# Kernel tuning notes

Hardware: AMD Instinct MI355X
Metric: run time of the kernel (lower is better)

## Reference

```python
"""Two-layer conditioned hybrid decoder trunk.

Layer 0 (even): adaLN-modulated RMSNorm, then ONE combined input projection
whose columns are split between a short gated convolution mixer (A, 8 channel
groups of 64) and an HGRN2 gated linear recurrence with state expansion
(B, 4 heads, 128x128 state per head, chunkwise form). The two outputs are
concatenated and sent through ONE output projection, followed by a gated
residual add and an adaLN-modulated squared-ReLU MLP.
Layer 1 (odd): adaLN-modulated RMSNorm, gMLP-style chunked spatial gating
(C, 4 head groups, 128x128 causal position-mixing matrix per group), gated
residual add, squared-ReLU MLP. A final RMSNorm closes the trunk.

Inputs: x (BATCH, SEQ, D_MODEL) float32, c (BATCH, D_MODEL) float32, params.
Output: (BATCH, SEQ, D_MODEL).
"""
import jax, jax.numpy as jnp
from jax import lax
import numpy as np

D_MODEL = 1024
BATCH = 8
SEQ = 4096
DEPTH = 2

N_EVEN = (DEPTH + 1) // 2
N_ODD = DEPTH // 2
EPS = 1e-6
A_WIDTH = D_MODEL // 2
CONV_WIDTH = 3
B_WIDTH = D_MODEL // 2
HG_HEADS = 4
HG_DK = B_WIDTH // HG_HEADS
HG_DV = B_WIDTH // HG_HEADS
HG_CHUNK = 64
IN0_SIZES = (A_WIDTH, A_WIDTH, A_WIDTH, B_WIDTH, B_WIDTH, B_WIDTH, B_WIDTH)
IN0_COLS = sum(IN0_SIZES)
IN0_SPLITS = tuple(int(s) for s in np.cumsum(IN0_SIZES)[:-1])
GM_WIDTH = D_MODEL
GM_GROUPS = 4
GM_CHUNK = 128
D_FF = 4 * D_MODEL


def rmsnorm(x, g):
    xf = x.astype(jnp.float32)
    inv = lax.rsqrt(jnp.mean(xf * xf, axis=-1, keepdims=True) + EPS)
    return (xf * inv).astype(x.dtype) * g


def layernorm(x, g, b):
    xf = x.astype(jnp.float32)
    mu = jnp.mean(xf, axis=-1, keepdims=True)
    xc = xf - mu
    inv = lax.rsqrt(jnp.mean(xc * xc, axis=-1, keepdims=True) + EPS)
    return (xc * inv).astype(x.dtype) * g + b


def ada_modulation(c, w, b):
    m = jnp.einsum('bd,de->be', jax.nn.silu(c), w) + b
    return jnp.split(m[:, None, :], 6, axis=-1)


def short_conv_mixer(gate_b, gate_c, h, w_conv, b_conv):
    z = gate_c * h
    s = z.shape[1]
    zp = jnp.pad(z, ((0, 0), (CONV_WIDTH - 1, 0), (0, 0)))
    conv = b_conv
    for tap in range(CONV_WIDTH):
        conv = conv + zp[:, tap:tap + s, :] * w_conv[tap]
    return gate_b * conv


def hgrn2_mixer(q, f_logit, i, g, lower_bound, gain):
    f32 = jnp.float32
    bsz, s, _ = q.shape
    n_chunks = s // HG_CHUNK
    lb = lower_bound.astype(f32)
    f = lb + (1.0 - lb) * jax.nn.sigmoid(f_logit.astype(f32))
    log_f = jnp.log(f)
    k = 1.0 - f

    def to_chunks(t, d):
        return t.reshape(bsz, n_chunks, HG_CHUNK, HG_HEADS, d).transpose(1, 0, 3, 2, 4)

    qc = to_chunks(q.astype(f32), HG_DK)
    kc = to_chunks(k, HG_DK)
    lfc = to_chunks(log_f, HG_DK)
    vc = to_chunks(i.astype(f32), HG_DV)
    causal = jnp.tril(jnp.ones((HG_CHUNK, HG_CHUNK), dtype=bool))[:, :, None]

    def step(state, inp):
        qb, kb, lfb, vb = inp
        cum = jnp.cumsum(lfb, axis=2)
        o_inter = jnp.einsum('bhck,bhkv->bhcv', qb * jnp.exp(cum), state)
        diff = cum[:, :, :, None, :] - cum[:, :, None, :, :]
        decay = jnp.exp(jnp.where(causal, diff, -jnp.inf))
        scores = jnp.einsum('bhtk,bhtsk,bhsk->bhts', qb, decay, kb)
        o_intra = jnp.einsum('bhts,bhsv->bhtv', scores, vb)
        last = cum[:, :, -1:, :]
        k_dec = kb * jnp.exp(last - cum)
        new_state = (jnp.exp(last[:, :, 0, :])[..., None] * state
                     + jnp.einsum('bhck,bhcv->bhkv', k_dec, vb))
        return new_state, o_inter + o_intra

    s0 = jnp.zeros((bsz, HG_HEADS, HG_DK, HG_DV), f32)
    _, o = lax.scan(step, s0, (qc, kc, lfc, vc))
    o = o.transpose(1, 0, 3, 2, 4).reshape(bsz, s, HG_HEADS, HG_DV)
    o = o * lax.rsqrt(jnp.mean(o * o, axis=-1, keepdims=True) + EPS)
    o = o.reshape(bsz, s, HG_HEADS * HG_DV) * gain.astype(f32) * jax.nn.silu(g.astype(f32))
    return o.astype(q.dtype)


def spatial_gating_mixer(z, ln_g, ln_b, w_s, b_s):
    u, v = jnp.split(z, 2, axis=-1)
    v = layernorm(v, ln_g, ln_b)
    bsz, s, e = v.shape
    vc = v.reshape(bsz, s // GM_CHUNK, GM_CHUNK, GM_GROUPS, e // GM_GROUPS)
    mask = jnp.tril(jnp.ones((GM_CHUNK, GM_CHUNK), dtype=w_s.dtype))
    w = w_s * mask
    mixed = jnp.einsum('gts,bnsgd->bntgd', w, vc) + b_s.T[None, None, :, :, None]
    return u * mixed.reshape(bsz, s, e)


def setup_inputs(seed: int = 0) -> dict:
    key = jax.random.key(seed)
    ks = jax.random.split(key, 24)
    nrm = jax.random.normal
    D = D_MODEL
    inp = {}
    inp["x"] = nrm(ks[0], (BATCH, SEQ, D), jnp.float32)
    inp["c"] = nrm(ks[1], (BATCH, D), jnp.float32)
    inp["ada_w"] = nrm(ks[2], (DEPTH, D, 6 * D), jnp.float32) * D ** -0.5
    inp["ada_b"] = nrm(ks[3], (DEPTH, 6 * D), jnp.float32) * 0.02
    inp["norm_mix_g"] = 1.0 + 0.02 * nrm(ks[4], (DEPTH, D), jnp.float32)
    inp["norm_ffn_g"] = 1.0 + 0.02 * nrm(ks[5], (DEPTH, D), jnp.float32)
    inp["w_in0"] = nrm(ks[6], (N_EVEN, D, IN0_COLS), jnp.float32) * D ** -0.5
    inp["conv_w"] = nrm(ks[7], (N_EVEN, CONV_WIDTH, A_WIDTH), jnp.float32) * CONV_WIDTH ** -0.5
    inp["conv_b"] = 0.02 * nrm(ks[8], (N_EVEN, A_WIDTH), jnp.float32)
    inp["hg_lb"] = 0.5 * nrm(ks[9], (DEPTH + 1, B_WIDTH), jnp.float32)
    inp["hg_gain"] = 1.0 + 0.02 * nrm(ks[10], (N_EVEN, B_WIDTH), jnp.float32)
    inp["w_out0"] = nrm(ks[11], (N_EVEN, A_WIDTH + B_WIDTH, D), jnp.float32) * (A_WIDTH + B_WIDTH) ** -0.5
    inp["w_in1"] = nrm(ks[12], (N_ODD, D, 2 * GM_WIDTH), jnp.float32) * D ** -0.5
    inp["b_in1"] = 0.02 * nrm(ks[13], (N_ODD, 2 * GM_WIDTH), jnp.float32)
    inp["gm_ln_g"] = 1.0 + 0.02 * nrm(ks[14], (N_ODD, GM_WIDTH), jnp.float32)
    inp["gm_ln_b"] = 0.02 * nrm(ks[15], (N_ODD, GM_WIDTH), jnp.float32)
    inp["gm_ws"] = nrm(ks[16], (N_ODD, GM_GROUPS, GM_CHUNK, GM_CHUNK), jnp.float32) * GM_CHUNK ** -0.5
    inp["gm_bs"] = 1.0 + 0.02 * nrm(ks[17], (N_ODD, GM_GROUPS, GM_CHUNK), jnp.float32)
    inp["w_out1"] = nrm(ks[18], (N_ODD, GM_WIDTH, D), jnp.float32) * GM_WIDTH ** -0.5
    inp["w_ff1"] = nrm(ks[19], (DEPTH, D, D_FF), jnp.float32) * D ** -0.5
    inp["w_ff2"] = nrm(ks[20], (DEPTH, D_FF, D), jnp.float32) * D_FF ** -0.5
    inp["final_g"] = 1.0 + 0.02 * nrm(ks[21], (D,), jnp.float32)
    return inp


def reference(x, c, ada_w, ada_b, norm_mix_g, norm_ffn_g, w_in0, conv_w, conv_b,
              hg_lb, hg_gain, w_out0, w_in1, b_in1, gm_ln_g, gm_ln_b, gm_ws, gm_bs,
              w_out1, w_ff1, w_ff2, final_g):
    lower_bounds = jnp.cumsum(jax.nn.softmax(hg_lb.astype(jnp.float32), axis=0), axis=0)
    for layer in range(DEPTH):
        sh1, sc1, g1, sh2, sc2, g2 = ada_modulation(c, ada_w[layer], ada_b[layer])
        h = rmsnorm(x, norm_mix_g[layer]) * (1.0 + sc1) + sh1
        j = layer // 2
        if layer % 2 == 0:
            p = jnp.einsum('bsd,de->bse', h, w_in0[j])
            a_b, a_c, a_h, b_q, b_f, b_i, b_g = jnp.split(p, IN0_SPLITS, axis=-1)
            y_a = short_conv_mixer(a_b, a_c, a_h, conv_w[j], conv_b[j])
            y_b = hgrn2_mixer(b_q, b_f, b_i, b_g, lower_bounds[layer], hg_gain[j])
            y = jnp.einsum('bse,ed->bsd', jnp.concatenate([y_a, y_b], axis=-1), w_out0[j])
        else:
            z = jax.nn.gelu(jnp.einsum('bsd,de->bse', h, w_in1[j]) + b_in1[j])
            y = spatial_gating_mixer(z, gm_ln_g[j], gm_ln_b[j], gm_ws[j], gm_bs[j])
            y = jnp.einsum('bse,ed->bsd', y, w_out1[j])
        x = x + g1 * y
        h = rmsnorm(x, norm_ffn_g[layer]) * (1.0 + sc2) + sh2
        hid = jnp.square(jax.nn.relu(jnp.einsum('bsd,df->bsf', h, w_ff1[layer])))
        x = x + g2 * jnp.einsum('bsf,fd->bsd', hid, w_ff2[layer])
    return rmsnorm(x, final_g)
```

## Files before the change

### kernel.hip

```cpp
#include <hip/hip_runtime.h>
#include <hip/hip_cooperative_groups.h>
#include <cstdio>
#include <cstdint>
namespace cg = cooperative_groups;
namespace pg8 {
#define PG8_LAS __attribute__((address_space(3)))
typedef unsigned short bf16_t;
typedef short bf16x8 __attribute__((ext_vector_type(8)));
typedef float f32x4 __attribute__((ext_vector_type(4)));
typedef unsigned u32x4 __attribute__((ext_vector_type(4)));
constexpr int BM = 256, BK = 64, HALF = 128, HTB = HALF * BK * 2  , STAGE_BYTES = 8 * HTB, NXCD = 8, WGM = 8;

__host__ __device__ __forceinline__ int lds_byte(int r, int c) { const int st = (r >> 4) * 2 + (c >> 5), rr = r & 15, cc = c & 31, ob = rr * 64 + cc * 2; return st * 1024 + (ob ^ (((ob >> 9) & 1) << 5)); }
__host__ __device__ __forceinline__ void stage_rc(int b, int& R, int& C) { const int st = b / 1024, sb = b % 1024, swz = sb ^ (((sb >> 9) & 1) << 5); R = (st >> 1) * 16 + swz / 64; C = (st & 1) * 32 + (swz % 64) / 2; }
__host__ __device__ __forceinline__ int perm32(int rho) { const int n = rho >> 4, i = rho & 15; return 8 * (i >> 2) + 4 * n + (i & 3); }

struct Unit { int pm, pn; };
struct Gemm { const bf16_t* A; const bf16_t* Bt; int M, N, K; };

struct StaticOrder {
    int nM, nN, nwg, G, c;
    __host__ __device__ void init(int M, int N, int G_, int c_) { nM = M / BM; nN = N / BM; nwg = nM * nN; G = G_; c = c_; }
    __host__ __device__ bool next(int i, Unit& u) const {
        const long L = (long)i * G + c; if (L >= nwg) return false;
// ... 255 lines not shown
__device__ __forceinline__ unsigned pk2(float lo, float hi) { const f32x2_t v = {lo, hi}; const bf16x2_t b = __builtin_convertvector(v, bf16x2_t); return __builtin_bit_cast(unsigned, b); }
__device__ __forceinline__ unsigned short f2bf(float f) { return __builtin_bit_cast(unsigned short, (__bf16)f); }
__device__ __forceinline__ float wave_sum(float v) {
#pragma unroll
    for (int o = 1; o < 64; o <<= 1) v += __shfl_xor(v, o);
    return v;
}
__device__ __forceinline__ float sigmoidf_(float x) { return __builtin_amdgcn_rcpf(1.0f + __expf(-x)); }
__device__ __forceinline__ float siluf_(float x) { return x * sigmoidf_(x); }

__device__ __forceinline__ bf16x8 rowfrag(LAS const unsigned char* T, int pitchB, int r0, int k0, int fr, int fq) {
    return *(LAS const bf16x8*)(T + (r0 + fr) * pitchB + (k0 + 8 * fq) * 2);
}
typedef short v4i16_t __attribute__((ext_vector_type(4)));
__device__ __forceinline__ bf16x8 trfrag(LAS const unsigned char* T, int pitchB, int k0, int n0, int lane) {
    const int g = lane >> 4, q = (lane & 15) >> 2, pp = lane & 3;
    LAS const unsigned char* p0 = T + (k0 + 8 * g + q) * pitchB + (n0 + 4 * pp) * 2;
    const v4i16_t a = __builtin_amdgcn_ds_read_tr16_b64_v4i16((LAS v4i16_t*)p0);
    const v4i16_t b = __builtin_amdgcn_ds_read_tr16_b64_v4i16((LAS v4i16_t*)(p0 + 4 * pitchB));
    return (bf16x8){a.x, a.y, a.z, a.w, b.x, b.y, b.z, b.w};
}
#define MFMA16(a, b, c) __builtin_amdgcn_mfma_f32_16x16x32_bf16((a), (b), (c), 0, 0, 0)

#define XB_TMO      128
#define XB_XCNT(j)  (256  + 64 * (j))
#define XB_XSUB(j)  (1280 + 64 * (j))
#define XB_XGEN(j)  (2304 + 64 * (j))
#define XB_TOP      3328
#define XB_TOPGEN   3392
#define XCD_BAR_WORDS 3456
#define XB_SPIN_CAP (1u << 18)

__device__ __forceinline__ unsigned xb_ld(unsigned* p)              { return __hip_atomic_load(p, __ATOMIC_RELAXED, __HIP_MEMORY_SCOPE_AGENT); }
__device__ __forceinline__ unsigned xb_add(unsigned* p, unsigned v) { return __hip_atomic_fetch_add(p, v, __ATOMIC_RELAXED, __HIP_MEMORY_SCOPE_AGENT); }
__device__ __forceinline__ unsigned xb_xcc_id() { return (unsigned)__builtin_amdgcn_s_getreg((3 << 11) | 20) & 0xFu; }
#define XB_SPIN(cond, bar) do { unsigned _sp = 0; while (cond) { __builtin_amdgcn_s_sleep(1); \
    if ((++_sp & 255u) == 0u) { if (xb_ld(&(bar)[XB_TMO])) break; if (_sp > XB_SPIN_CAP) { atomicAdd(&(bar)[XB_TMO], 1u); break; } } } } while (0)

struct XcdBarrier {
    unsigned* bar; unsigned x;
    volatile LAS unsigned* st;
};

__device__ __forceinline__ XcdBarrier xcd_barrier_post(unsigned* bar, volatile LAS unsigned* st) {
    XcdBarrier b; b.bar = bar; b.x = xb_xcc_id(); b.st = st;
    if (threadIdx.x == 0) (void)xb_add(&bar[XB_XCNT(b.x)], 1u);
    return b;
}
__device__ __forceinline__ void xcd_barrier_complete(unsigned* bar, unsigned x, unsigned& nloc, unsigned& nx) {
    const unsigned G = gridDim.x * gridDim.y * gridDim.z;
    unsigned sum, cnt, mine, sp = 0u;
    for (;;) {
        sum = 0u; cnt = 0u; mine = 0u;
#pragma unroll
        for (unsigned j = 0; j < 16; ++j) { const unsigned c = xb_ld(&bar[XB_XCNT(j)]); sum += c; cnt += (c > 0u) ? 1u : 0u; mine = (j == x) ? c : mine; }
        if (sum == G) break;
        __builtin_amdgcn_s_sleep(1);
        if ((++sp & 255u) == 0u) { if (xb_ld(&bar[XB_TMO])) break; if (sp > XB_SPIN_CAP) { atomicAdd(&bar[XB_TMO], 1u); break; } }
    }
    nloc = mine > 0u ? mine : 1u; nx = cnt > 0u ? cnt : 1u;
}

__device__ __forceinline__ void xcd_barrier(const XcdBarrier& b) {
    asm volatile("s_waitcnt vmcnt(0)" ::: "memory");
    __syncthreads();
    if (threadIdx.x == 0) {
        unsigned* bar = b.bar;
        __builtin_amdgcn_s_waitcnt(0);
        unsigned nloc = b.st[0], nx = b.st[1];
        if (nloc == 0u) { xcd_barrier_complete(bar, b.x, nloc, nx); b.st[0] = nloc; b.st[1] = nx; }
        const unsigned old = xb_add(&bar[XB_XSUB(b.x)], 1u);
        const unsigned gen = old / nloc;
        if (old + 1u == (gen + 1u) * nloc) {
            __builtin_amdgcn_fence(__ATOMIC_RELEASE, "agent");
            asm volatile("s_waitcnt vmcnt(0)" ::: "memory");
            const unsigned og = xb_add(&bar[XB_TOP], 1u);
            const unsigned tg = og / nx;
            if (og + 1u == (tg + 1u) * nx) xb_add(&bar[XB_TOPGEN], 1u);
            else XB_SPIN(xb_ld(&bar[XB_TOPGEN]) == tg, bar);
            __builtin_amdgcn_fence(__ATOMIC_ACQUIRE, "agent");
            xb_add(&bar[XB_XGEN(b.x)], 1u);
            asm volatile("s_waitcnt vmcnt(0)" ::: "memory");
        } else {
            XB_SPIN(xb_ld(&bar[XB_XGEN(b.x)]) == gen, bar);
            __builtin_amdgcn_fence(__ATOMIC_ACQUIRE, "agent");
            asm volatile("s_waitcnt vmcnt(0)" ::: "memory");
        }
    }
    __syncthreads();
}

__device__ __forceinline__ void transpose_item(const float* W, int K, int N, bf16* WT, LAS float* scr, int item, int lane) {
    const int nblk = N / 32, kb = item / nblk, nb = item % nblk, k0 = 64 * kb, n0 = 32 * nb;
    float tv[32];
#pragma unroll
    for (int i = 0; i < 32; ++i) tv[i] = W[(size_t)(k0 + 2 * i + (lane >> 5)) * N + n0 + (lane & 31)];
#pragma unroll
    for (int i = 0; i < 32; ++i) scr[(2 * i + (lane >> 5)) * 33 + (lane & 31)] = tv[i];
    asm volatile("s_waitcnt lgkmcnt(0)" ::: "memory");
    const int c = lane & 7;
#pragma unroll
    for (int j = 0; j < 4; ++j) { const int n = (lane >> 3) + 8 * j; const LAS float* s = scr + (8 * c) * 33 + n;
        v4u o; o.x = pk2(s[0 * 33], s[1 * 33]); o.y = pk2(s[2 * 33], s[3 * 33]); o.z = pk2(s[4 * 33], s[5 * 33]); o.w = pk2(s[6 * 33], s[7 * 33]);
        *(v4u*)(WT + (size_t)(n0 + n) * K + k0 + 8 * c) = o; }
    asm volatile("s_waitcnt lgkmcnt(0)" ::: "memory");
}
__device__ __forceinline__ void phase_prologue(const Args& a, LAS unsigned char* lds, int tid, int lane, int wave, int G) {
    LAS float* sc = (LAS float*)lds;
    const float* c = a.in[1];
    for (int i = tid; i < 8192; i += NT) sc[i] = siluf_(c[i]);
    __syncthreads();
    float* modp = (float*)(a.ws + WS_MODP);
    for (int it = blockIdx.x; it < 2 * NCH * 12; it += G) {
        const int l = it / (NCH * 12), r = it % (NCH * 12), ch = r / 12, eb = r % 12, e = eb * 512 + tid;
        const float* w = a.in[2] + ((size_t)l * 1024 + ch * 64) * 6144 + e;
        float acc0 = 0.f, acc1 = 0.f, acc2 = 0.f, acc3 = 0.f, acc4 = 0.f, acc5 = 0.f, acc6 = 0.f, acc7 = 0.f;
        const LAS float* s = sc + ch * 64;
#pragma unroll 16
        for (int d = 0; d < 64; ++d) { const float wv = w[(size_t)d * 6144];
            acc0 += s[d] * wv; acc1 += s[1024 + d] * wv; acc2 += s[2048 + d] * wv; acc3 += s[3072 + d] * wv;
            acc4 += s[4096 + d] * wv; acc5 += s[5120 + d] * wv; acc6 += s[6144 + d] * wv; acc7 += s[7168 + d] * wv; }
        float* o = modp + (size_t)((ch * 2 + l) * 8) * 6144 + e;
        o[0] = acc0; o[6144] = acc1; o[2 * 6144] = acc2; o[3 * 6144] = acc3; o[4 * 6144] = acc4; o[5 * 6144] = acc5; o[6 * 6144] = acc6; o[7 * 6144] = acc7;
    }
    __syncthreads();
    LAS float* scr = (LAS float*)(lds + 32768 + wave * 8704);
    const int gw = blockIdx.x * 8 + wave, NGW = G * 8;
    constexpr int I0 = 1792, I1 = 512, I2 = 1024, I3 = 512, I4 = 2048, I5 = 2048;
    constexpr int NITEMS = I0 + I1 + I2 + I3 + 2 * I4 + 2 * I5;
    for (int it = gw; it < NITEMS; it += NGW) {
        int r = it;
        if (r < I0) { transpose_item(a.in[6], 1024, NIN0, (bf16*)(a.ws + WS_WIN0), scr, r, lane); continue; } r -= I0;
        if (r < I1) { transpose_item(a.in[11], 1024, 1024, (bf16*)(a.ws + WS_WOUT0), scr, r, lane); continue; } r -= I1;
        if (r < I2) { transpose_item(a.in[12], 1024, NIN1, (bf16*)(a.ws + WS_WIN1), scr, r, lane); continue; } r -= I2;
        if (r < I3) { transpose_item(a.in[18], 1024, 1024, (bf16*)(a.ws + WS_WOUT1), scr, r, lane); continue; } r -= I3;
        if (r < 2 * I4) { const int l = r / I4; transpose_item(a.in[19] + (size_t)l * 1024 * 4096, 1024, 4096, (bf16*)(a.ws + WS_WFF1) + (size_t)l * 4096 * 1024, scr, r % I4, lane); continue; } r -= 2 * I4;
        { const int l = r / I5; transpose_item(a.in[20] + (size_t)l * 4096 * 1024, 4096, 1024, (bf16*)(a.ws + WS_WFF2) + (size_t)l * 1024 * 4096, scr, r % I5, lane); }
    }
}

template <bool PARTIAL>
__device__ __forceinline__ float modval(const Args& a, int l, int b, int idx) {
    if (PARTIAL) {
        const float* modp = (const float*)(a.ws + WS_MODP);
        float s = a.in[3][l * 6144 + idx];
#pragma unroll
        for (int ch = 0; ch < NCH; ++ch) s += modp[(size_t)((ch * 2 + l) * 8 + b) * 6144 + idx];
        return s;
    } else {
        return ((const float*)(a.ws + WS_MODF))[(size_t)(l * 8 + b) * 6144 + idx];
    }
}
template <bool PARTIAL>
__device__ __forceinline__ void phase_norm(const Args& a, const float* xsrc, const float* gvec, int l, int jshift, int jscale, int tid, int lane, int wave, int G) {
    bf16* h = (bf16*)(a.ws + WS_H);
    if (PARTIAL) {
        float* modf = (float*)(a.ws + WS_MODF);
        for (int i = blockIdx.x * NT + tid; i < 2 * 8 * 6144; i += G * NT) { const int ll = i / 49152, bb = (i / 6144) % 8, idx = i % 6144; modf[i] = modval<true>(a, ll, bb, idx); }
    }
    for (int blk = blockIdx.x; blk < 256; blk += G) {
        const int b = blk >> 5;
        f32x4 gs[4], sh[4];
#pragma unroll
        for (int j = 0; j < 4; ++j) { const int col = lane * 4 + 256 * j;
#pragma unroll
            for (int i = 0; i < 4; ++i) { gs[j][i] = gvec[col + i] * (1.0f + modval<PARTIAL>(a, l, b, jscale * 1024 + col + i)); sh[j][i] = modval<PARTIAL>(a, l, b, jshift * 1024 + col + i); } }
        const float* xb = xsrc + (size_t)blk * 128 * 1024;
        f32x4 nx[4];
#pragma unroll
        for (int j = 0; j < 4; ++j) nx[j] = ((const f32x4*)(xb + (size_t)wave * 1024) + lane)[64 * j];
        for (int r = wave; r < 128; r += 8) {
            const size_t m = (size_t)blk * 128 + r;
            f32x4 v[4]; float ss = 0.f;
#pragma unroll
            for (int j = 0; j < 4; ++j) { v[j] = nx[j]; ss += (v[j].x * v[j].x + v[j].y * v[j].y) + (v[j].z * v[j].z + v[j].w * v[j].w); }
            if (r + 8 < 128) {
#pragma unroll
                for (int j = 0; j < 4; ++j) nx[j] = ((const f32x4*)(xb + (size_t)(r + 8) * 1024) + lane)[64 * j];
            }
            const float inv = 1.0f / sqrtf(wave_sum(ss) * (1.0f / 1024.0f) + EPS);
            v2u* o8 = (v2u*)(h + m * 1024) + lane;
#pragma unroll
            for (int j = 0; j < 4; ++j) { const f32x4 o = v[j] * inv * gs[j] + sh[j]; v2u w; w.x = pk2(o.x, o.y); w.y = pk2(o.z, o.w); o8[64 * j] = w; }
        }
    }
}
__device__ __forceinline__ void unpack8(const v4u w, float (&x)[16], int o) {
#pragma unroll
    for (int i = 0; i < 4; ++i) { x[o + 2 * i] = bflo(w[i]); x[o + 2 * i + 1] = bfhi(w[i]); }
}
__device__ __forceinline__ void phase_norm_bf(const Args& a, const float* gvec, int l, int jshift, int jscale, int tid, int lane, int wave, int G) {
    bf16* h = (bf16*)(a.ws + WS_H); const bf16* xr = (const bf16*)(a.ws + WS_XR);
    for (int blk = blockIdx.x; blk < 256; blk += G) {
        const int b = blk >> 5;
        float gs[16], sh[16];
#pragma unroll
        for (int j = 0; j < 2; ++j)
#pragma unroll
            for (int i = 0; i < 8; ++i) { const int col = lane * 8 + 512 * j + i; gs[8 * j + i] = gvec[col] * (1.0f + modval<false>(a, l, b, jscale * 1024 + col)); sh[8 * j + i] = modval<false>(a, l, b, jshift * 1024 + col); }
        const bf16* xb = xr + (size_t)blk * 128 * 1024 + lane * 8;
        v4u n0 = *(const v4u*)(xb + (size_t)wave * 1024), n1 = *(const v4u*)(xb + (size_t)wave * 1024 + 512);
        for (int r = wave; r < 128; r += 8) {
            float x[16]; unpack8(n0, x, 0); unpack8(n1, x, 8);
            if (r + 8 < 128) { n0 = *(const v4u*)(xb + (size_t)(r + 8) * 1024); n1 = *(const v4u*)(xb + (size_t)(r + 8) * 1024 + 512); }
            float ss = 0.f;
#pragma unroll
            for (int i = 0; i < 16; ++i) ss += x[i] * x[i];
            const float inv = 1.0f / sqrtf(wave_sum(ss) * (1.0f / 1024.0f) + EPS);
            bf16* ho = h + ((size_t)blk * 128 + r) * 1024 + lane * 8;
#pragma unroll
            for (int j = 0; j < 2; ++j) { v4u w;
#pragma unroll
                for (int i = 0; i < 4; ++i) w[i] = pk2(x[8 * j + 2 * i] * inv * gs[8 * j + 2 * i] + sh[8 * j + 2 * i], x[8 * j + 2 * i + 1] * inv * gs[8 * j + 2 * i + 1] + sh[8 * j + 2 * i + 1]);
                *(v4u*)(ho + 512 * j) = w; }
        }
    }
}
__device__ __forceinline__ void phase_final_norm(const Args& a, int lane, int wave, int G) {
    const float* g = a.in[21]; const bf16* xr = (const bf16*)(a.ws + WS_XR);
    float gs[16];
#pragma unroll
    for (int j = 0; j < 2; ++j)
#pragma unroll
        for (int i = 0; i < 8; ++i) gs[8 * j + i] = g[lane * 8 + 512 * j + i];
    int m = blockIdx.x * 8 + wave;
    v4u n0 = (v4u){0u, 0u, 0u, 0u}, n1 = n0;
    if (m < M) { n0 = *(const v4u*)(xr + (size_t)m * 1024 + lane * 8); n1 = *(const v4u*)(xr + (size_t)m * 1024 + lane * 8 + 512); }
    for (; m < M; m += G * 8) {
        float x[16]; unpack8(n0, x, 0); unpack8(n1, x, 8);
        if (m + G * 8 < M) { n0 = *(const v4u*)(xr + (size_t)(m + G * 8) * 1024 + lane * 8); n1 = *(const v4u*)(xr + (size_t)(m + G * 8) * 1024 + lane * 8 + 512); }
        float ss = 0.f;
#pragma unroll
        for (int i = 0; i < 16; ++i) ss += x[i] * x[i];
        const float inv = 1.0f / sqrtf(wave_sum(ss) * (1.0f / 1024.0f) + EPS);
        float* o = a.out + (size_t)m * 1024 + lane * 8;
#pragma unroll
        for (int j = 0; j < 2; ++j) {
            *(f32x4*)(o + 512 * j) = (f32x4){x[8 * j] * inv * gs[8 * j], x[8 * j + 1] * inv * gs[8 * j + 1], x[8 * j + 2] * inv * gs[8 * j + 2], x[8 * j + 3] * inv * gs[8 * j + 3]};
            *(f32x4*)(o + 512 * j + 4) = (f32x4){x[8 * j + 4] * inv * gs[8 * j + 4], x[8 * j + 5] * inv * gs[8 * j + 5], x[8 * j + 6] * inv * gs[8 * j + 6], x[8 * j + 7] * inv * gs[8 * j + 7]};
        }
    }
}

__device__ __forceinline__ void conv_mixer(const Args& a, int tid, int G) {
    const bf16* p = (const bf16*)(a.ws + WS_P); bf16* y = (bf16*)(a.ws + WS_H);
    const float* cw = a.in[7]; const float* cb = a.in[8];
    for (int it = blockIdx.x * NT + tid; it < M * 64; it += G * NT) {
        const int m = it >> 6, c0 = (it & 63) * 8, t = m & (SEQ - 1);
        const bf16* pr = p + (size_t)m * NIN0 + c0;
        float conv[8];
#pragma unroll
        for (int i = 0; i < 8; ++i) conv[i] = cb[c0 + i];
#pragma unroll
        for (int tap = 0; tap < 3; ++tap) {
            const int dt = 2 - tap;
            if (t - dt >= 0) {
                const v4u cc = *(const v4u*)(pr - (size_t)dt * NIN0 + 512), hh = *(const v4u*)(pr - (size_t)dt * NIN0 + 1024);
#pragma unroll
                for (int i = 0; i < 4; ++i) {
                    conv[2 * i] += cw[tap * 512 + c0 + 2 * i] * (bflo(cc[i]) * bflo(hh[i]));
                    conv[2 * i + 1] += cw[tap * 512 + c0 + 2 * i + 1] * (bfhi(cc[i]) * bfhi(hh[i]));
                }
            }
        }
        const v4u bb = *(const v4u*)pr;
        v4u o;
#pragma unroll
        for (int i = 0; i < 4; ++i) o[i] = pk2(bflo(bb[i]) * conv[2 * i], bfhi(bb[i]) * conv[2 * i + 1]);
        *(v4u*)(y + (size_t)m * 1024 + c0) = o;
    }
}
constexpr int HP = 272;
constexpr int HG_SEG = 0, HG_QD = 2048, HG_QR = 19456, HG_KR = 36864, HG_V = 54272, HG_S = 71680, HG_P = 106496, HG_O = 19456;
constexpr int PP = 144;
constexpr int OP = 528;
__device__ __forceinline__ void hg_cum(const Args& a, LAS unsigned char* lds, int tid, int m0, int h, float (&cum)[16], float (&kk)[16], float& mid, float& last) {
    const int k = tid & 127, seg = tid >> 7, ch = h * 128 + k;
    const float* lbp = a.in[9];
    const float l0 = lbp[ch], l1 = lbp[512 + ch], l2 = lbp[1024 + ch], mx = fmaxf(l0, fmaxf(l1, l2));
    const float e0 = __expf(l0 - mx), e1 = __expf(l1 - mx), e2 = __expf(l2 - mx), lb = e0 / (e0 + e1 + e2);
    const bf16* p = (const bf16*)(a.ws + WS_P) + (size_t)(m0 + seg * 16) * NIN0 + 2048 + ch;
    float run = 0.f;
#pragma unroll
    for (int i = 0; i < 16; ++i) { const float x = bf2f(p[(size_t)i * NIN0]); const float f = lb + (1.0f - lb) * sigmoidf_(x); run += __logf(f); cum[i] = run; kk[i] = 1.0f - f; }
    LAS float* st = (LAS float*)(lds + HG_SEG);
    st[seg * 128 + k] = run;
    __syncthreads();
    const float s0 = st[k], s1 = st[128 + k], s2 = st[256 + k], s3 = st[384 + k];
    const float off = seg == 0 ? 0.f : (seg == 1 ? s0 : (seg == 2 ? s0 + s1 : s0 + s1 + s2));
    mid = s0 + s1; last = (s0 + s1) + (s2 + s3);
#pragma unroll
    for (int i = 0; i < 16; ++i) cum[i] += off;
}
__device__ __forceinline__ void load_tile128(LAS unsigned char* dst, const bf16* src, size_t src_pitch, int rows, int tid) {
    for (int id = tid; id < rows * 16; id += NT) { const int r = id >> 4, c = id & 15; *(LAS v4u*)(dst + r * HP + c * 16) = *(const v4u*)(src + (size_t)r * src_pitch + c * 8); }
}
__device__ __forceinline__ void hg_pass_a(const Args& a, LAS unsigned char* lds, int tid, int lane, int wave, int G) {
    const bf16* p = (const bf16*)(a.ws + WS_P);
    bf16* loc = (bf16*)a.out; float* dec = (float*)(a.ws + WS_DEC);
    for (int unit = blockIdx.x; unit < 2048; unit += G) {
        const int b = unit >> 8, h = (unit >> 6) & 3, c = unit & 63, m0 = b * SEQ + c * 64;
        float cum[16], kk[16], mid, last;
        hg_cum(a, lds, tid, m0, h, cum, kk, mid, last);
        const int k = tid & 127, seg = tid >> 7;
#pragma unroll
        for (int i = 0; i < 16; ++i) *(LAS unsigned short*)(lds + HG_KR + (seg * 16 + i) * HP + k * 2) = f2bf(kk[i] * __expf(last - cum[i]));
        if (seg == 0) dec[unit * 128 + k] = __expf(last);
        load_tile128(lds + HG_V, p + (size_t)m0 * NIN0 + 2560 + h * 128, NIN0, 64, tid);
        __syncthreads();
        f32x4 acc[8];
#pragma unroll
        for (int n = 0; n < 8; ++n) acc[n] = (f32x4){0.f, 0.f, 0.f, 0.f};
#pragma unroll
        for (int ks = 0; ks < 2; ++ks) {
            const bf16x8 B = trfrag(lds + HG_KR, HP, 32 * ks, 16 * wave, lane);
#pragma unroll
            for (int n = 0; n < 8; ++n) { const bf16x8 A = trfrag(lds + HG_V, HP, 32 * ks, 16 * n, lane); acc[n] = MFMA16(A, B, acc[n]); }
        }
        const int fr = lane & 15, fq = lane >> 4;
        bf16* lo = loc + (size_t)unit * 16384 + (16 * wave + fr) * 128 + 4 * fq;
#pragma unroll
        for (int n = 0; n < 8; ++n) { v2u w; w.x = pk2(acc[n][0], acc[n][1]); w.y = pk2(acc[n][2], acc[n][3]); *(v2u*)(lo + 16 * n) = w; }
        __syncthreads();
    }
}
__device__ __forceinline__ void hg_pass_b(const Args& a, int tid, int G) {
    const bf16* loc = (const bf16*)a.out; const float* dec = (const float*)(a.ws + WS_DEC); bf16* st = (bf16*)(a.ws + WS_S);
    for (int idx = blockIdx.x * NT + tid; idx < 32 * 128 * 32; idx += G * NT) {
        const int bh = idx >> 12, k = (idx >> 5) & 127, v4 = idx & 31;
        f32x4 S = (f32x4){0.f, 0.f, 0.f, 0.f};
        const size_t e0 = (size_t)bh * 64 * 16384 + k * 128 + v4 * 4;
#pragma unroll 8
        for (int c = 0; c < 64; ++c) {
            const v2u Lw = *(const v2u*)(loc + e0 + (size_t)c * 16384); const float d = dec[(bh * 64 + c) * 128 + k];
            const f32x4 L = (f32x4){bflo(Lw.x), bfhi(Lw.x), bflo(Lw.y), bfhi(Lw.y)};
            v2u w; w.x = pk2(S.x, S.y); w.y = pk2(S.z, S.w);
            *(v2u*)(st + e0 + (size_t)c * 16384) = w;
            S = S * d + L;
        }
    }
}
__device__ __forceinline__ void hg_pass_c(const Args& a, LAS unsigned char* lds, int tid, int lane, int wave, int G) {
    const bf16* p = (const bf16*)(a.ws + WS_P); const bf16* stg = (const bf16*)(a.ws + WS_S); bf16* y = (bf16*)(a.ws + WS_H);
    const float* gain = a.in[10];
    const int fr = lane & 15, fq = lane >> 4;
    for (int unit = blockIdx.x; unit < 2048; unit += G) {
        const int b = unit >> 8, h = (unit >> 6) & 3, c = unit & 63, m0 = b * SEQ + c * 64;
        {
            float cum[16], kk[16], mid, last;
            hg_cum(a, lds, tid, m0, h, cum, kk, mid, last);
            const int k = tid & 127, seg = tid >> 7;
            const bf16* qp = p + (size_t)(m0 + seg * 16) * NIN0 + 1536 + h * 128 + k;
#pragma unroll
            for (int i = 0; i < 16; ++i) {
                const float q = bf2f(qp[(size_t)i * NIN0]);
                const int o = (seg * 16 + i) * HP + k * 2;
                *(LAS unsigned short*)(lds + HG_QD + o) = f2bf(q * __expf(cum[i]));
                *(LAS unsigned short*)(lds + HG_QR + o) = f2bf(q * __expf(fminf(cum[i] - mid, 80.f)));
                *(LAS unsigned short*)(lds + HG_KR + o) = f2bf(kk[i] * __expf(fminf(mid - cum[i], 80.f)));
            }
        }
        load_tile128(lds + HG_V, p + (size_t)m0 * NIN0 + 2560 + h * 128, NIN0, 64, tid);
        load_tile128(lds + HG_S, stg + (size_t)unit * 16384, 128, 128, tid);
        __syncthreads();
        {
            const int tt = wave >> 1;
#pragma unroll
            for (int j = 0; j < 2; ++j) {
                const int stl = (wave & 1) * 2 + j;
                f32x4 sc = (f32x4){0.f, 0.f, 0.f, 0.f};
                if (stl <= tt) {
#pragma unroll
                    for (int ks = 0; ks < 4; ++ks) sc = MFMA16(rowfrag(lds + HG_QR, HP, 16 * tt, 32 * ks, fr, fq), rowfrag(lds + HG_KR, HP, 16 * stl, 32 * ks, fr, fq), sc);
                }
#pragma unroll
                for (int r = 0; r < 4; ++r) { const int t = 16 * tt + 4 * fq + r, s = 16 * stl + fr;
                    *(LAS unsigned short*)(lds + HG_P + t * PP + s * 2) = f2bf(s <= t ? sc[r] : 0.f); }
            }
        }
        __syncthreads();
        {
            const int tt = wave >> 1, n0 = (wave & 1) * 4;
            f32x4 acc[4];
#pragma unroll
            for (int n = 0; n < 4; ++n) acc[n] = (f32x4){0.f, 0.f, 0.f, 0.f};
#pragma unroll
            for (int ks = 0; ks < 4; ++ks) { const bf16x8 A = rowfrag(lds + HG_QD, HP, 16 * tt, 32 * ks, fr, fq);
#pragma unroll
                for (int n = 0; n < 4; ++n) acc[n] = MFMA16(A, trfrag(lds + HG_S, HP, 32 * ks, 16 * (n0 + n), lane), acc[n]); }
#pragma unroll
            for (int ks = 0; ks < 2; ++ks) { const bf16x8 A = rowfrag(lds + HG_P, PP, 16 * tt, 32 * ks, fr, fq);
#pragma unroll
                for (int n = 0; n < 4; ++n) acc[n] = MFMA16(A, trfrag(lds + HG_V, HP, 32 * ks, 16 * (n0 + n), lane), acc[n]); }
#pragma unroll
            for (int n = 0; n < 4; ++n)
#pragma unroll
                for (int r = 0; r < 4; ++r) *(LAS float*)(lds + HG_O + (16 * tt + 4 * fq + r) * OP + (16 * (n0 + n) + fr) * 4) = acc[n][r];
        }
        __syncthreads();
        {
            const int t = tid >> 3, part = tid & 7, v0 = part * 16;
            f32x4 o[4]; float ss = 0.f;
#pragma unroll
            for (int j = 0; j < 4; ++j) { o[j] = *(LAS const f32x4*)(lds + HG_O + t * OP + (v0 + 4 * j) * 4); ss += (o[j].x * o[j].x + o[j].y * o[j].y) + (o[j].z * o[j].z + o[j].w * o[j].w); }
            ss += __shfl_xor(ss, 1); ss += __shfl_xor(ss, 2); ss += __shfl_xor(ss, 4);
            const float inv = 1.0f / sqrtf(ss * (1.0f / 128.0f) + EPS);
            const bf16* gp = p + (size_t)(m0 + t) * NIN0 + 3072 + h * 128 + v0;
            const v4u g0 = *(const v4u*)gp, g1 = *(const v4u*)(gp + 8);
            const float* gn = gain + h * 128 + v0;
            v4u w0, w1;
#pragma unroll
            for (int i = 0; i < 4; ++i) {
                const float ga = bflo(g0[i]), gb = bfhi(g0[i]), gc = bflo(g1[i]), gd = bfhi(g1[i]);
                const int e = 2 * i;
                const float oa = o[e >> 2][e & 3], ob = o[(e + 1) >> 2][(e + 1) & 3], oc = o[(8 + e) >> 2][(8 + e) & 3], od = o[(9 + e) >> 2][(9 + e) & 3];
                w0[i] = pk2(oa * inv * gn[e] * siluf_(ga), ob * inv * gn[e + 1] * siluf_(gb));
                w1[i] = pk2(oc * inv * gn[8 + e] * siluf_(gc), od * inv * gn[9 + e] * siluf_(gd));
            }
            bf16* yo = y + (size_t)(m0 + t) * 1024 + 512 + h * 128 + v0;
            *(v4u*)yo = w0; *(v4u*)(yo + 8) = w1;
        }
        __syncthreads();
    }
}

constexpr int SG_STAT = 0, SG_W = 1024, SG_V = 35840, SGVP = 528;
__device__ __forceinline__ void phase_sgu(const Args& a, LAS unsigned char* lds, int tid, int lane, int wave, int G) {
    const bf16* z = (const bf16*)(a.ws + WS_P); bf16* y = (bf16*)(a.ws + WS_H);
    const float* lng = a.in[14]; const float* lnb = a.in[15]; const float* ws = a.in[16]; const float* bs = a.in[17];
    const int fr = lane & 15, fq = lane >> 4;
    for (int unit = blockIdx.x; unit < 256; unit += G) {
        const int m0 = unit * 128;
        LAS float* stt = (LAS float*)(lds + SG_STAT);
        for (int r = wave; r < 128; r += 8) {
            const bf16* vr = z + (size_t)(m0 + r) * NIN1 + 1024 + lane * 8;
            const v4u a0 = *(const v4u*)vr, a1 = *(const v4u*)(vr + 512);
            float x[16];
#pragma unroll
            for (int i = 0; i < 4; ++i) { x[2 * i] = bflo(a0[i]); x[2 * i + 1] = bfhi(a0[i]); x[8 + 2 * i] = bflo(a1[i]); x[9 + 2 * i] = bfhi(a1[i]); }
            float s = 0.f;
#pragma unroll
            for (int i = 0; i < 16; ++i) s += x[i];
            const float mean = wave_sum(s) * (1.0f / 1024.0f);
            float q = 0.f;
#pragma unroll
            for (int i = 0; i < 16; ++i) { const float d = x[i] - mean; q += d * d; }
            const float rstd = 1.0f / sqrtf(wave_sum(q) * (1.0f / 1024.0f) + EPS);
            if (lane == 0) { stt[2 * r] = mean; stt[2 * r + 1] = rstd; }
        }
        __syncthreads();
        for (int g = 0; g < 4; ++g) {
            {
                const int t = tid >> 2, s0 = (tid & 3) * 32;
                const float* wr = ws + (size_t)g * 16384 + t * 128 + s0;
#pragma unroll
                for (int j = 0; j < 4; ++j) {
                    const f32x4 w0 = *(const f32x4*)(wr + 8 * j), w1 = *(const f32x4*)(wr + 8 * j + 4);
                    const int s = s0 + 8 * j;
                    v4u o;
                    o.x = pk2(s + 0 <= t ? w0.x : 0.f, s + 1 <= t ? w0.y : 0.f); o.y = pk2(s + 2 <= t ? w0.z : 0.f, s + 3 <= t ? w0.w : 0.f);
                    o.z = pk2(s + 4 <= t ? w1.x : 0.f, s + 5 <= t ? w1.y : 0.f); o.w = pk2(s + 6 <= t ? w1.z : 0.f, s + 7 <= t ? w1.w : 0.f);
                    *(LAS v4u*)(lds + SG_W + t * HP + s * 2) = o;
                }
            }
#pragma unroll 2
            for (int i = 0; i < 8; ++i) {
                const int id = tid + NT * i, s = id >> 5, dc = (id & 31) * 8, col = g * 256 + dc;
                const v4u vv = *(const v4u*)(z + (size_t)(m0 + s) * NIN1 + 1024 + col);
                const float mean = stt[2 * s], rstd = stt[2 * s + 1];
                const f32x4 g0 = *(const f32x4*)(lng + col), g1 = *(const f32x4*)(lng + col + 4), b0 = *(const f32x4*)(lnb + col), b1 = *(const f32x4*)(lnb + col + 4);
                v4u o;
                o.x = pk2((bflo(vv.x) - mean) * rstd * g0.x + b0.x, (bfhi(vv.x) - mean) * rstd * g0.y + b0.y);
                o.y = pk2((bflo(vv.y) - mean) * rstd * g0.z + b0.z, (bfhi(vv.y) - mean) * rstd * g0.w + b0.w);
                o.z = pk2((bflo(vv.z) - mean) * rstd * g1.x + b1.x, (bfhi(vv.z) - mean) * rstd * g1.y + b1.y);
                o.w = pk2((bflo(vv.w) - mean) * rstd * g1.z + b1.z, (bfhi(vv.w) - mean) * rstd * g1.w + b1.w);
                *(LAS v4u*)(lds + SG_V + s * SGVP + dc * 2) = o;
            }
            __syncthreads();
            f32x4 acc[16];
#pragma unroll
            for (int n = 0; n < 16; ++n) acc[n] = (f32x4){0.f, 0.f, 0.f, 0.f};
            for (int ks = 0; ks < 4; ++ks) {
                if (32 * ks > 16 * wave + 15) break;
                const bf16x8 A = rowfrag(lds + SG_W, HP, 16 * wave, 32 * ks, fr, fq);
#pragma unroll
                for (int n = 0; n < 16; ++n) acc[n] = MFMA16(A, trfrag(lds + SG_V, SGVP, 32 * ks, 16 * n, lane), acc[n]);
            }
            __syncthreads();
#pragma unroll
            for (int r = 0; r < 4; ++r) {
                const int t = 16 * wave + 4 * fq + r; const float bsv = bs[g * 128 + t];
#pragma unroll
                for (int n = 0; n < 16; ++n) *(LAS unsigned short*)(lds + SG_V + t * SGVP + (16 * n + fr) * 2) = f2bf(acc[n][r] + bsv);
            }
            __syncthreads();
#pragma unroll 4
            for (int i = 0; i < 8; ++i) {
                const int id = tid + NT * i, t = id >> 5, dc = (id & 31) * 8;
                const v4u mx = *(LAS const v4u*)(lds + SG_V + t * SGVP + dc * 2);
                const v4u uu = *(const v4u*)(z + (size_t)(m0 + t) * NIN1 + g * 256 + dc);
                v4u o;
#pragma unroll
                for (int j = 0; j < 4; ++j) o[j] = pk2(bflo(mx[j]) * bflo(uu[j]), bfhi(mx[j]) * bfhi(uu[j]));
                *(v4u*)(y + (size_t)(m0 + t) * 1024 + g * 256 + dc) = o;
            }
            __syncthreads();
        }
    }
}

#ifndef MK_N_LAUNCHES
#define MK_N_LAUNCHES 1
#endif

__global__ void __launch_bounds__(512, 2) fwd(Args a) {
    extern __shared__ __attribute__((aligned(16))) unsigned char lds_raw[];
    LAS unsigned char* lds = (LAS unsigned char*)lds_raw;
    cg::grid_group grid = cg::this_grid();
    volatile LAS unsigned* MISC = (volatile LAS unsigned*)(lds + MISC_OFF);
    if (threadIdx.x < 16) MISC[threadIdx.x] = 0u;
    __syncthreads();
    const XcdBarrier xbar = xcd_barrier_post((unsigned*)(a.ws + WS_BAR), MISC + 8);
    const int lo = a.ph_lo, hi = a.ph_hi;
#define IN(k) (lo <= (k) && (k) < hi)
#ifndef DBL_MASK
#define DBL_MASK 0
#endif
#define REP(k) _Pragma("unroll 1") for (int rep_ = 0; rep_ <= ((DBL_MASK >> (k)) & 1); ++rep_)
#define SEAM(k) do { if (IN(k) && IN((k) + 1)) { xcd_barrier(xbar); } } while (0)
#define PHASE_VARS int tid = threadIdx.x; asm volatile("" : "+v"(tid)); int G = gridDim.x; asm volatile("" : "+s"(G)); \
    const int lane = tid & 63, wave = __builtin_amdgcn_readfirstlane(tid >> 6); (void)lane; (void)wave; \
    bf16* const H = (bf16*)(a.ws + WS_H); bf16* const P = (bf16*)(a.ws + WS_P); const float* const modf = (const float*)(a.ws + WS_MODF); (void)H; (void)P; (void)modf;
#define GEMM_RES(ph, l, ffn) if (IN(ph)) REP(ph) { PHASE_VARS \
        const bf16* Bt = (ffn) ? (const bf16*)(a.ws + WS_WFF2) + (size_t)(l) * 1024 * 4096 : (const bf16*)(a.ws + ((l) ? WS_WOUT1 : WS_WOUT0)); \
        pg8::Gemm g{(ffn) ? P : H, Bt, M, 1024, (ffn) ? 4096 : 1024}; pg8::StaticOrder S; S.init(M, 1024, G, (int)blockIdx.x); \
        if ((ph) == 6) { pg8::EpiResGateBf<true> E{a.in[0], (bf16*)(a.ws + WS_XR), modf + (size_t)(l) * 8 * 6144 + ((ffn) ? 5 : 2) * 1024}; \
            pg8::gemm_phase<pg8::EpiResGateBf<true>, pg8::StaticOrder, false, true>(lds, g, S, E); } \
        else { pg8::EpiResGateBf<false> E{a.ws + WS_XR, (bf16*)(a.ws + WS_XR), modf + (size_t)(l) * 8 * 6144 + ((ffn) ? 5 : 2) * 1024}; \
            pg8::gemm_phase<pg8::EpiResGateBf<false>, pg8::StaticOrder, false, true>(lds, g, S, E); } } SEAM(ph);
#define GEMM_FF1(ph, l) if (IN(ph)) REP(ph) { PHASE_VARS \
        pg8::Gemm g{H, (const bf16*)(a.ws + WS_WFF1) + (size_t)(l) * 4096 * 1024, M, FF, 1024}; pg8::StaticOrder S; S.init(M, FF, G, (int)blockIdx.x); \
        pg8::EpiBf16<2> E{P, FF, nullptr}; \
        pg8::gemm_phase<pg8::EpiBf16<2>, pg8::StaticOrder, true, true>(lds, g, S, E); } SEAM(ph);
#define NORM(ph, l, ffn) if (IN(ph)) REP(ph) { PHASE_VARS \
        phase_norm_bf(a, ((ffn) ? a.in[5] : a.in[4]) + (l) * 1024, (l), (ffn) ? 3 : 0, (ffn) ? 4 : 1, tid, lane, wave, G); } SEAM(ph);

    if (a.ph_hi > NPH) grid.sync();
    if (IN(0)) REP(0) { PHASE_VARS phase_prologue(a, lds, tid, lane, wave, G); } SEAM(0);
    if (IN(1)) REP(1) { PHASE_VARS phase_norm<true>(a, a.in[0], a.in[4], 0, 0, 1, tid, lane, wave, G); } SEAM(1);
    if (IN(2)) REP(2) { PHASE_VARS
        pg8::Gemm g{H, (const bf16*)(a.ws + WS_WIN0), M, NIN0, 1024}; pg8::StaticOrder S; S.init(M, NIN0, G, (int)blockIdx.x);
        pg8::EpiBf16<0> E{P, NIN0, nullptr};
        pg8::gemm_phase<pg8::EpiBf16<0>, pg8::StaticOrder, true, true>(lds, g, S, E); } SEAM(2);
    if (IN(3)) REP(3) { PHASE_VARS conv_mixer(a, tid, G); hg_pass_a(a, lds, tid, lane, wave, G); } SEAM(3);
    if (IN(4)) REP(4) { PHASE_VARS hg_pass_b(a, tid, G); } SEAM(4);
    if (IN(5)) REP(5) { PHASE_VARS hg_pass_c(a, lds, tid, lane, wave, G); } SEAM(5);
    GEMM_RES(6, 0, false)
    NORM(7, 0, true)
    GEMM_FF1(8, 0)
    GEMM_RES(9, 0, true)
    NORM(10, 1, false)
    if (IN(11)) REP(11) { PHASE_VARS
        pg8::Gemm g{H, (const bf16*)(a.ws + WS_WIN1), M, NIN1, 1024}; pg8::StaticOrder S; S.init(M, NIN1, G, (int)blockIdx.x);
        pg8::EpiBf16<1> E{P, NIN1, a.in[13]};
        pg8::gemm_phase<pg8::EpiBf16<1>, pg8::StaticOrder, true, true>(lds, g, S, E); } SEAM(11);
    if (IN(12)) REP(12) { PHASE_VARS phase_sgu(a, lds, tid, lane, wave, G); } SEAM(12);
    GEMM_RES(13, 1, false)
    NORM(14, 1, true)
    GEMM_FF1(15, 1)
    GEMM_RES(16, 1, true)
    if (IN(17)) REP(17) { PHASE_VARS phase_final_norm(a, lane, wave, G); }
}
}

extern "C" void kernel_launch(void* const* d_in, const int* in_sizes, int n_in, void* d_out, int out_size, void* d_ws, size_t ws_size, hipStream_t stream) {
    using namespace mk;
    static int grid = 0;
    if (grid == 0) {
        if (n_in != 22 || out_size != M * D || ws_size < WS_END) { fprintf(stderr, "kernel_launch: unexpected shapes (n_in %d out %d ws %zu)\n", n_in, out_size, ws_size); grid = -1; return; }
        int dev = 0, cus = 0, per_cu = 0;
        (void)hipGetDevice(&dev); (void)hipDeviceGetAttribute(&cus, hipDeviceAttributeMultiprocessorCount, dev);
        if (hipFuncSetAttribute((const void*)fwd, hipFuncAttributeMaxDynamicSharedMemorySize, LDS_BYTES) != hipSuccess) fprintf(stderr, "kernel_launch: hipFuncSetAttribute failed\n");
        if (hipOccupancyMaxActiveBlocksPerMultiprocessor(&per_cu, (const void*)fwd, NT, LDS_BYTES) != hipSuccess || per_cu < 1) { fprintf(stderr, "kernel_launch: occupancy query says %d\n", per_cu); per_cu = 1; }
        (void)hipGetLastError();
        grid = cus * per_cu;
        if (grid <= 0) grid = 256;
    }
    if (grid < 0) return;
    if (hipMemsetAsync((char*)d_ws + WS_BAR, 0, BAR_ZERO_BYTES, stream) != hipSuccess) fprintf(stderr, "kernel_launch: memset of barrier words failed\n");
    Args a{};
    for (int i = 0; i < 22; ++i) a.in[i] = (const float*)d_in[i];
    a.out = (float*)d_out; a.ws = (unsigned char*)d_ws;
#if MK_N_LAUNCHES == 1
    a.ph_lo = 0; a.ph_hi = NPH;
    void* args[] = {&a};
    hipError_t e = hipLaunchCooperativeKernel((const void*)fwd, dim3(grid), dim3(NT), args, LDS_BYTES, stream);
    if (e != hipSuccess) fprintf(stderr, "cooperative launch failed: %s (grid %d)\n", hipGetErrorString(e), grid);
#else
    for (int ph = 0; ph < NPH; ++ph) {
        a.ph_lo = ph; a.ph_hi = ph + 1;
        hipLaunchKernelGGL(fwd, dim3(grid), dim3(NT), LDS_BYTES, stream, a);
    }
#endif
}
```

Measured before the change: 1.934 ms.

## Prefetch tiles before cumsum, stage modulation in LDS, single-pass LN stats

```diff
diff --git a/kernel.hip b/kernel.hip
--- a/kernel.hip
+++ b/kernel.hip
@@ -431,7 +431,7 @@
     }
 }
 template <bool PARTIAL>
-__device__ __forceinline__ void phase_norm(const Args& a, const float* xsrc, const float* gvec, int l, int jshift, int jscale, int tid, int lane, int wave, int G) {
+__device__ __forceinline__ void phase_norm(const Args& a, LAS unsigned char* lds, const float* xsrc, const float* gvec, int l, int jshift, int jscale, int tid, int lane, int wave, int G) {
     bf16* h = (bf16*)(a.ws + WS_H);
     if (PARTIAL) {
         float* modf = (float*)(a.ws + WS_MODF);
@@ -440,10 +440,22 @@
     for (int blk = blockIdx.x; blk < 256; blk += G) {
         const int b = blk >> 5;
         f32x4 gs[4], sh[4];
+        if (PARTIAL) {
+            LAS float* mv = (LAS float*)lds;
+            __syncthreads();
+#pragma unroll
+            for (int i = 0; i < 4; ++i) { const int e = tid + NT * i; mv[e] = modval<true>(a, l, b, (e < 1024 ? jscale * 1024 + e : jshift * 1024 + e - 1024)); }
+            __syncthreads();
+#pragma unroll
+            for (int j = 0; j < 4; ++j) { const int col = lane * 4 + 256 * j;
+#pragma unroll
+                for (int i = 0; i < 4; ++i) { gs[j][i] = gvec[col + i] * (1.0f + mv[col + i]); sh[j][i] = mv[1024 + col + i]; } }
+        } else {
 #pragma unroll
         for (int j = 0; j < 4; ++j) { const int col = lane * 4 + 256 * j;
 #pragma unroll
             for (int i = 0; i < 4; ++i) { gs[j][i] = gvec[col + i] * (1.0f + modval<PARTIAL>(a, l, b, jscale * 1024 + col + i)); sh[j][i] = modval<PARTIAL>(a, l, b, jshift * 1024 + col + i); } }
+        }
         const float* xb = xsrc + (size_t)blk * 128 * 1024;
         f32x4 nx[4];
 #pragma unroll
@@ -574,18 +586,27 @@
 __device__ __forceinline__ void load_tile128(LAS unsigned char* dst, const bf16* src, size_t src_pitch, int rows, int tid) {
     for (int id = tid; id < rows * 16; id += NT) { const int r = id >> 4, c = id & 15; *(LAS v4u*)(dst + r * HP + c * 16) = *(const v4u*)(src + (size_t)r * src_pitch + c * 8); }
 }
+template <int N16> __device__ __forceinline__ void tile_ld(v4u (&t)[N16], const bf16* src, size_t src_pitch, int tid) {
+#pragma unroll
+    for (int i = 0; i < N16; ++i) { const int id = tid + NT * i, r = id >> 4, c = id & 15; t[i] = *(const v4u*)(src + (size_t)r * src_pitch + c * 8); }
+}
+template <int N16> __device__ __forceinline__ void tile_st(const v4u (&t)[N16], LAS unsigned char* dst, int tid) {
+#pragma unroll
+    for (int i = 0; i < N16; ++i) { const int id = tid + NT * i, r = id >> 4, c = id & 15; *(LAS v4u*)(dst + r * HP + c * 16) = t[i]; }
+}
 __device__ __forceinline__ void hg_pass_a(const Args& a, LAS unsigned char* lds, int tid, int lane, int wave, int G) {
     const bf16* p = (const bf16*)(a.ws + WS_P);
     bf16* loc = (bf16*)a.out; float* dec = (float*)(a.ws + WS_DEC);
     for (int unit = blockIdx.x; unit < 2048; unit += G) {
         const int b = unit >> 8, h = (unit >> 6) & 3, c = unit & 63, m0 = b * SEQ + c * 64;
+        v4u vt[2]; tile_ld<2>(vt, p + (size_t)m0 * NIN0 + 2560 + h * 128, NIN0, tid);
         float cum[16], kk[16], mid, last;
         hg_cum(a, lds, tid, m0, h, cum, kk, mid, last);
         const int k = tid & 127, seg = tid >> 7;
 #pragma unroll
         for (int i = 0; i < 16; ++i) *(LAS unsigned short*)(lds + HG_KR + (seg * 16 + i) * HP + k * 2) = f2bf(kk[i] * __expf(last - cum[i]));
         if (seg == 0) dec[unit * 128 + k] = __expf(last);
-        load_tile128(lds + HG_V, p + (size_t)m0 * NIN0 + 2560 + h * 128, NIN0, 64, tid);
+        tile_st<2>(vt, lds + HG_V, tid);
         __syncthreads();
         f32x4 acc[8];
 #pragma unroll
@@ -609,7 +630,7 @@
         const int bh = idx >> 12, k = (idx >> 5) & 127, v4 = idx & 31;
         f32x4 S = (f32x4){0.f, 0.f, 0.f, 0.f};
         const size_t e0 = (size_t)bh * 64 * 16384 + k * 128 + v4 * 4;
-#pragma unroll 8
+#pragma unroll 16
         for (int c = 0; c < 64; ++c) {
             const v2u Lw = *(const v2u*)(loc + e0 + (size_t)c * 16384); const float d = dec[(bh * 64 + c) * 128 + k];
             const f32x4 L = (f32x4){bflo(Lw.x), bfhi(Lw.x), bflo(Lw.y), bfhi(Lw.y)};
@@ -625,22 +646,28 @@
     const int fr = lane & 15, fq = lane >> 4;
     for (int unit = blockIdx.x; unit < 2048; unit += G) {
         const int b = unit >> 8, h = (unit >> 6) & 3, c = unit & 63, m0 = b * SEQ + c * 64;
+        v4u vt[2], stt4[4];
+        tile_ld<2>(vt, p + (size_t)m0 * NIN0 + 2560 + h * 128, NIN0, tid);
+        tile_ld<4>(stt4, stg + (size_t)unit * 16384, 128, tid);
         {
+            const int k = tid & 127, seg = tid >> 7;
+            const bf16* qp = p + (size_t)(m0 + seg * 16) * NIN0 + 1536 + h * 128 + k;
+            unsigned short qraw[16];
+#pragma unroll
+            for (int i = 0; i < 16; ++i) qraw[i] = qp[(size_t)i * NIN0];
             float cum[16], kk[16], mid, last;
             hg_cum(a, lds, tid, m0, h, cum, kk, mid, last);
-            const int k = tid & 127, seg = tid >> 7;
-            const bf16* qp = p + (size_t)(m0 + seg * 16) * NIN0 + 1536 + h * 128 + k;
 #pragma unroll
             for (int i = 0; i < 16; ++i) {
-                const float q = bf2f(qp[(size_t)i * NIN0]);
+                const float q = bf2f(qraw[i]);
                 const int o = (seg * 16 + i) * HP + k * 2;
                 *(LAS unsigned short*)(lds + HG_QD + o) = f2bf(q * __expf(cum[i]));
                 *(LAS unsigned short*)(lds + HG_QR + o) = f2bf(q * __expf(fminf(cum[i] - mid, 80.f)));
                 *(LAS unsigned short*)(lds + HG_KR + o) = f2bf(kk[i] * __expf(fminf(mid - cum[i], 80.f)));
             }
         }
-        load_tile128(lds + HG_V, p + (size_t)m0 * NIN0 + 2560 + h * 128, NIN0, 64, tid);
-        load_tile128(lds + HG_S, stg + (size_t)unit * 16384, 128, 128, tid);
+        tile_st<2>(vt, lds + HG_V, tid);
+        tile_st<4>(stt4, lds + HG_S, tid);
         __syncthreads();
         {
             const int tt = wave >> 1;
@@ -711,21 +738,21 @@
     for (int unit = blockIdx.x; unit < 256; unit += G) {
         const int m0 = unit * 128;
         LAS float* stt = (LAS float*)(lds + SG_STAT);
-        for (int r = wave; r < 128; r += 8) {
-            const bf16* vr = z + (size_t)(m0 + r) * NIN1 + 1024 + lane * 8;
-            const v4u a0 = *(const v4u*)vr, a1 = *(const v4u*)(vr + 512);
-            float x[16];
-#pragma unroll
-            for (int i = 0; i < 4; ++i) { x[2 * i] = bflo(a0[i]); x[2 * i + 1] = bfhi(a0[i]); x[8 + 2 * i] = bflo(a1[i]); x[9 + 2 * i] = bfhi(a1[i]); }
-            float s = 0.f;
-#pragma unroll
-            for (int i = 0; i < 16; ++i) s += x[i];
-            const float mean = wave_sum(s) * (1.0f / 1024.0f);
-            float q = 0.f;
-#pragma unroll
-            for (int i = 0; i < 16; ++i) { const float d = x[i] - mean; q += d * d; }
-            const float rstd = 1.0f / sqrtf(wave_sum(q) * (1.0f / 1024.0f) + EPS);
-            if (lane == 0) { stt[2 * r] = mean; stt[2 * r + 1] = rstd; }
+        {
+            const bf16* vb = z + (size_t)m0 * NIN1 + 1024 + lane * 8;
+            v4u a0 = *(const v4u*)(vb + (size_t)wave * NIN1), a1 = *(const v4u*)(vb + (size_t)wave * NIN1 + 512);
+            for (int r = wave; r < 128; r += 8) {
+                float x[16]; unpack8(a0, x, 0); unpack8(a1, x, 8);
+                if (r + 8 < 128) { a0 = *(const v4u*)(vb + (size_t)(r + 8) * NIN1); a1 = *(const v4u*)(vb + (size_t)(r + 8) * NIN1 + 512); }
+                float s = 0.f, q = 0.f;
+#pragma unroll
+                for (int i = 0; i < 16; ++i) { s += x[i]; q += x[i] * x[i]; }
+#pragma unroll
+                for (int o = 1; o < 64; o <<= 1) { s += __shfl_xor(s, o); q += __shfl_xor(q, o); }
+                const float mean = s * (1.0f / 1024.0f);
+                const float var = fmaxf(q * (1.0f / 1024.0f) - mean * mean, 0.f);
+                if (lane == 0) { stt[2 * r] = mean; stt[2 * r + 1] = 1.0f / sqrtf(var + EPS); }
+            }
         }
         __syncthreads();
         for (int g = 0; g < 4; ++g) {
@@ -826,7 +853,7 @@
 
     if (a.ph_hi > NPH) grid.sync();
     if (IN(0)) REP(0) { PHASE_VARS phase_prologue(a, lds, tid, lane, wave, G); } SEAM(0);
-    if (IN(1)) REP(1) { PHASE_VARS phase_norm<true>(a, a.in[0], a.in[4], 0, 0, 1, tid, lane, wave, G); } SEAM(1);
+    if (IN(1)) REP(1) { PHASE_VARS phase_norm<true>(a, lds, a.in[0], a.in[4], 0, 0, 1, tid, lane, wave, G); } SEAM(1);
     if (IN(2)) REP(2) { PHASE_VARS
         pg8::Gemm g{H, (const bf16*)(a.ws + WS_WIN0), M, NIN0, 1024}; pg8::StaticOrder S; S.init(M, NIN0, G, (int)blockIdx.x);
         pg8::EpiBf16<0> E{P, NIN0, nullptr};
```

Measured after the change: 1.906 ms. No clear change (-1.4%).
